# Performance work log

Measured on AMD Instinct MI355X. Metric: run time of the kernel, lower is better.

## Reference

```python
import math, functools
import jax, jax.numpy as jnp
from jax import lax

D_MODEL = 1024
BATCH = 8
SEQ = 2048
DEPTH = 1
DEC_BATCH = 32
DEC_SEQ = 8
PAST_LEN = 8192
PAGE_SIZE = 128

N_HEADS = 8
N_KV_HEADS = 2
HEAD_DIM = 64
GROUP = N_HEADS // N_KV_HEADS
ATTN_WIDTH = N_HEADS * HEAD_DIM
KV_WIDTH = N_KV_HEADS * HEAD_DIM
ATTN_SCALE = HEAD_DIM ** -0.5
N_IDX_HEADS = 4
IDX_DIM = 64
IDX_SCALE = (IDX_DIM * N_IDX_HEADS) ** -0.5
TOPK_MAX = 256
Q_BLOCK = 128
N_BUCKETS = 32
MAX_DISTANCE = 128
D_CONV = 512
CONV_WIDTH = 3
N_KEYS = 128
N_EXPERTS = N_KEYS * N_KEYS
PEER_HEADS = 8
PEER_KEY_DIM = 128
PEER_HALF = PEER_KEY_DIM // 2
PEER_TOPK_HALF = 16
PEER_TOPK = 16
PEER_BLOCK = 128
DN_ALPHA = (2 * DEPTH) ** 0.25
DN_BETA = (8 * DEPTH) ** -0.25
LN_EPS = 1e-5
MIX_WIDTHS = (ATTN_WIDTH, KV_WIDTH, KV_WIDTH, N_IDX_HEADS * IDX_DIM, N_IDX_HEADS, IDX_DIM,
              D_CONV, D_CONV, D_CONV, D_MODEL, D_MODEL)
D_MIX_IN = sum(MIX_WIDTHS)


def layer_norm(x, g, b):
    xf = x.astype(jnp.float32)
    mu = jnp.mean(xf, axis=-1, keepdims=True)
    var = jnp.mean(jnp.square(xf - mu), axis=-1, keepdims=True)
    return ((xf - mu) * lax.rsqrt(var + LN_EPS)).astype(x.dtype) * g + b


def split_columns(proj):
    parts, start = [], 0
    for w in MIX_WIDTHS:
        parts.append(proj[..., start:start + w])
        start += w
    return parts


def t5_bucket(dist):
    n = jnp.maximum(dist, 0)
    max_exact = N_BUCKETS // 2
    nf = jnp.maximum(n, 1).astype(jnp.float32)
    large = max_exact + (jnp.log(nf / max_exact) / math.log(MAX_DISTANCE / max_exact)
                         * (N_BUCKETS - max_exact)).astype(jnp.int32)
    large = jnp.minimum(large, N_BUCKETS - 1)
    return jnp.where(n < max_exact, n, large)


def indexer_scores(qi, wi, ki, q_pos, k_pos):
    dots = jnp.einsum('bqhd,bld->bqhl', qi, ki).astype(jnp.float32)
    s = jnp.einsum('bqhl,bqh->bql', jax.nn.relu(dots), wi.astype(jnp.float32)) * IDX_SCALE
    mask = k_pos[None, :] <= q_pos[:, None]
    return jnp.where(mask[None], s, -jnp.inf)


def sparse_attend(q, kg, vg, q_pos, sel, rel_bias):
    logits = jnp.einsum('bqgrd,bqkgd->bqgrk', q, kg).astype(jnp.float32) * ATTN_SCALE
    dist = q_pos[None, :, None] - sel
    bias = rel_bias[t5_bucket(dist)]
    bias = bias.reshape(*sel.shape, N_KV_HEADS, GROUP).transpose(0, 1, 3, 4, 2)
    logits = jnp.where((dist >= 0)[:, :, None, None, :], logits + bias.astype(jnp.float32), -jnp.inf)
    p = jax.nn.softmax(logits, axis=-1).astype(vg.dtype)
    o = jnp.einsum('bqgrk,bqkgd->bqgrd', p, vg)
    return o.reshape(o.shape[0], o.shape[1], ATTN_WIDTH)


def attn_prompt(q, k, v, qi, wi, ki, rel_bias):
    B, S = q.shape[0], q.shape[1]
    n_sel = min(TOPK_MAX, S // 4)
    nblk = S // Q_BLOCK
    k_pos = jnp.arange(S)

    def block(args):
        qb, qib, wib, q_pos = args
        scores = indexer_scores(qib, wib, ki, q_pos, k_pos)
        _, sel = lax.top_k(scores, n_sel)
        kg = jax.vmap(lambda kk, ii: kk[ii])(k, sel)
        vg = jax.vmap(lambda vv, ii: vv[ii])(v, sel)
        return sparse_attend(qb, kg, vg, q_pos, sel, rel_bias)

    def to_blocks(a):
        return jnp.swapaxes(a.reshape(B, nblk, Q_BLOCK, *a.shape[2:]), 0, 1)

    pos = jnp.arange(S).reshape(nblk, Q_BLOCK)
    out = lax.map(block, (to_blocks(q), to_blocks(qi), to_blocks(wi), pos))
    return jnp.swapaxes(out, 0, 1).reshape(B, S, ATTN_WIDTH)


def gather_paged(pool, page_table, new_rows, sel):
    B, T, K = sel.shape
    past = page_table.shape[1] * PAGE_SIZE
    is_past = sel < past
    p = jnp.minimum(sel, past - 1)
    phys = jnp.take_along_axis(page_table, (p // PAGE_SIZE).reshape(B, T * K), axis=1).reshape(B, T, K)
    from_past = pool[phys, p % PAGE_SIZE]
    j = jnp.clip(sel - past, 0, new_rows.shape[1] - 1)
    from_new = jax.vmap(lambda n, i: n[i])(new_rows, j)
    return jnp.where(is_past[..., None, None], from_past, from_new)


def attn_sample(q, k_new, v_new, qi, wi, ki_new, cache_k, cache_v, cache_ki, page_table, rel_bias):
    B, T = q.shape[0], q.shape[1]
    past = page_table.shape[1] * PAGE_SIZE
    L = past + T
    n_sel = min(TOPK_MAX, L // 4)
    ki_past = cache_ki[page_table].reshape(B, past, IDX_DIM)
    ki_all = jnp.concatenate([ki_past, ki_new], axis=1)
    q_pos = past + jnp.arange(T)
    scores = indexer_scores(qi, wi, ki_all, q_pos, jnp.arange(L))
    _, sel = lax.top_k(scores, n_sel)
    kg = gather_paged(cache_k, page_table, k_new, sel)
    vg = gather_paged(cache_v, page_table, v_new, sel)
    return sparse_attend(q, kg, vg, q_pos, sel, rel_bias)


def short_conv(bg, cg, xin, prev, conv_w, conv_b):
    u = cg * xin
    up = jnp.concatenate([prev, u], axis=1)
    T = u.shape[1]
    y = conv_b + sum(up[:, j:j + T] * conv_w[j] for j in range(CONV_WIDTH))
    return bg * y, up[:, up.shape[1] - (CONV_WIDTH - 1):]


def peer_ffn(h, wq, k1, k2, u_tab, v_tab):
    lead = h.shape[:-1]
    hf = h.reshape(-1, D_MODEL)
    n = hf.shape[0]
    hf = jnp.pad(hf, ((0, (-n) % PEER_BLOCK), (0, 0)))

    def block(hb):
        q = (hb @ wq).reshape(-1, PEER_HEADS, 2, PEER_HALF)
        s1 = jnp.einsum('nhd,kd->nhk', q[:, :, 0], k1).astype(jnp.float32)
        s2 = jnp.einsum('nhd,kd->nhk', q[:, :, 1], k2).astype(jnp.float32)
        v1, i1 = lax.top_k(s1, PEER_TOPK_HALF)
        v2, i2 = lax.top_k(s2, PEER_TOPK_HALF)
        cand = (v1[..., :, None] + v2[..., None, :]).reshape(*v1.shape[:-1], -1)
        cidx = (i1[..., :, None] * N_KEYS + i2[..., None, :]).reshape(*i1.shape[:-1], -1)
        sv, si = lax.top_k(cand, PEER_TOPK)
        eidx = jnp.take_along_axis(cidx, si, axis=-1)
        g = jax.nn.softmax(sv, axis=-1)
        a = jnp.einsum('nd,nhkd->nhk', hb, u_tab[eidx])
        act = (jax.nn.gelu(a.astype(jnp.float32)) * g).astype(hb.dtype)
        return jnp.einsum('nhk,nhkd->nd', act, v_tab[eidx])

    out = lax.map(block, hf.reshape(-1, PEER_BLOCK, D_MODEL))
    return out.reshape(-1, D_MODEL)[:n].reshape(*lead, D_MODEL)


def decoder_layer(x, c, prev_conv, attn_fn, w_ada, b_ada, w_in, conv_w, conv_b, w_o_attn, w_o_conv,
                  w_out, ln1_g, ln1_b, ln2_g, ln2_b, peer_wq, peer_k1, peer_k2, peer_u, peer_v):
    B, T = x.shape[0], x.shape[1]
    mod = (c @ w_ada + b_ada)[:, None, :]
    sh1, sc1, g1, sh2, sc2, g2 = jnp.split(mod, 6, axis=-1)
    h = x * (1 + sc1) + sh1
    q, k, v, qi, wi, ki, bg, cg, xin, ga, gb = split_columns(h @ w_in)
    q = q.reshape(B, T, N_KV_HEADS, GROUP, HEAD_DIM)
    k = k.reshape(B, T, N_KV_HEADS, HEAD_DIM)
    v = v.reshape(B, T, N_KV_HEADS, HEAD_DIM)
    qi = qi.reshape(B, T, N_IDX_HEADS, IDX_DIM)
    o_attn = attn_fn(q, k, v, qi, wi, ki)
    o_conv, conv_state = short_conv(bg, cg, xin, prev_conv, conv_w, conv_b)
    merged = jax.nn.sigmoid(ga) * (o_attn @ w_o_attn) + jax.nn.sigmoid(gb) * (o_conv @ w_o_conv)
    x = layer_norm(DN_ALPHA * x + g1 * (merged @ w_out), ln1_g, ln1_b)
    h2 = x * (1 + sc2) + sh2
    x = layer_norm(DN_ALPHA * x + g2 * peer_ffn(h2, peer_wq, peer_k1, peer_k2, peer_u, peer_v), ln2_g, ln2_b)
    return x, k, v, ki, conv_state


def setup_inputs(seed: int = 0) -> dict:
    key = jax.random.key(seed)
    ks = jax.random.split(key, 32)
    f32 = jnp.float32

    def nrm(k, shape, s=1.0):
        return jax.random.normal(k, shape, f32) * s

    n_pages = PAST_LEN // PAGE_SIZE
    n_used = DEC_BATCH * n_pages
    n_pool = n_used + max(1, n_used // 4)
    page_table = jax.random.permutation(ks[0], n_pool)[:n_used].reshape(DEC_BATCH, n_pages).astype(jnp.int32)
    return {
        "x_prompt": nrm(ks[1], (BATCH, SEQ, D_MODEL)),
        "x_sample": nrm(ks[2], (DEC_BATCH, DEC_SEQ, D_MODEL)),
        "c_prompt": nrm(ks[3], (BATCH, D_MODEL)),
        "c_sample": nrm(ks[4], (DEC_BATCH, D_MODEL)),
        "cache_k": nrm(ks[5], (DEPTH, n_pool, PAGE_SIZE, N_KV_HEADS, HEAD_DIM)),
        "cache_v": nrm(ks[6], (DEPTH, n_pool, PAGE_SIZE, N_KV_HEADS, HEAD_DIM)),
        "cache_kidx": nrm(ks[7], (DEPTH, n_pool, PAGE_SIZE, IDX_DIM)),
        "state_conv": nrm(ks[8], (DEPTH, DEC_BATCH, CONV_WIDTH - 1, D_CONV)),
        "page_table": page_table,
        "rel_bias": nrm(ks[9], (N_BUCKETS, N_HEADS), 0.5),
        "w_ada": nrm(ks[10], (DEPTH, D_MODEL, 6 * D_MODEL), 0.5 * D_MODEL ** -0.5),
        "b_ada": nrm(ks[11], (DEPTH, 6 * D_MODEL), 0.01),
        "w_in": nrm(ks[12], (DEPTH, D_MODEL, D_MIX_IN), D_MODEL ** -0.5),
        "conv_w": nrm(ks[13], (DEPTH, CONV_WIDTH, D_CONV), CONV_WIDTH ** -0.5),
        "conv_b": nrm(ks[14], (DEPTH, D_CONV), 0.01),
        "w_o_attn": nrm(ks[15], (DEPTH, ATTN_WIDTH, D_MODEL), DN_BETA * ATTN_WIDTH ** -0.5),
        "w_o_conv": nrm(ks[16], (DEPTH, D_CONV, D_MODEL), DN_BETA * D_CONV ** -0.5),
        "w_out": nrm(ks[17], (DEPTH, D_MODEL, D_MODEL), DN_BETA * D_MODEL ** -0.5),
        "ln1_g": 1.0 + nrm(ks[18], (DEPTH, D_MODEL), 0.02),
        "ln1_b": nrm(ks[19], (DEPTH, D_MODEL), 0.02),
        "ln2_g": 1.0 + nrm(ks[20], (DEPTH, D_MODEL), 0.02),
        "ln2_b": nrm(ks[21], (DEPTH, D_MODEL), 0.02),
        "peer_wq": nrm(ks[22], (DEPTH, D_MODEL, PEER_HEADS * PEER_KEY_DIM), D_MODEL ** -0.5),
        "peer_k1": nrm(ks[23], (DEPTH, N_KEYS, PEER_HALF), PEER_HALF ** -0.5),
        "peer_k2": nrm(ks[24], (DEPTH, N_KEYS, PEER_HALF), PEER_HALF ** -0.5),
        "peer_u": nrm(ks[25], (DEPTH, N_EXPERTS, D_MODEL), D_MODEL ** -0.5),
        "peer_v": nrm(ks[26], (DEPTH, N_EXPERTS, D_MODEL), DN_BETA * (PEER_HEADS * PEER_TOPK) ** -0.5),
    }


def reference(x_prompt, x_sample, c_prompt, c_sample, cache_k, cache_v, cache_kidx, state_conv, page_table,
              rel_bias, w_ada, b_ada, w_in, conv_w, conv_b, w_o_attn, w_o_conv, w_out, ln1_g, ln1_b,
              ln2_g, ln2_b, peer_wq, peer_k1, peer_k2, peer_u, peer_v):
    xp, xs = x_prompt, x_sample
    kp_l, vp_l, kip_l, cp_l, ks_l, vs_l, kis_l, cs_l = [], [], [], [], [], [], [], []
    for l in range(DEPTH):
        lw = (w_ada[l], b_ada[l], w_in[l], conv_w[l], conv_b[l], w_o_attn[l], w_o_conv[l], w_out[l],
              ln1_g[l], ln1_b[l], ln2_g[l], ln2_b[l], peer_wq[l], peer_k1[l], peer_k2[l], peer_u[l], peer_v[l])
        prev0 = jnp.zeros((xp.shape[0], CONV_WIDTH - 1, D_CONV), xp.dtype)
        fn_p = functools.partial(attn_prompt, rel_bias=rel_bias)
# ... rest of the reference not shown
```

## Files before the change

kernel.hip:

```cpp
#include <hip/hip_runtime.h>
#include <cstdio>
#include <cstdint>

#ifndef N_LAUNCHES
#define N_LAUNCHES 1
#endif

typedef unsigned short bf16_t;
typedef short bf16x8 __attribute__((ext_vector_type(8)));
typedef float f32x4 __attribute__((ext_vector_type(4)));
typedef float f32x16 __attribute__((ext_vector_type(16)));
typedef unsigned u32x4 __attribute__((ext_vector_type(4)));
typedef unsigned u32x2 __attribute__((ext_vector_type(2)));
#define LAS __attribute__((address_space(3)))

constexpr int D = 1024, NB_P = 8, SEQ = 2048, NB_S = 32, TS = 8, PAST = 8192, PAGE = 128, NPAGES = 64;
constexpr int NTP = NB_P * SEQ;
constexpr int NTS = NB_S * TS;
constexpr int NT = NTP + NTS;
constexpr int NMIX = 4676, NMIXP = 4736;
constexpr int C_Q = 0, C_K = 512, C_V = 640, C_QI = 768, C_KI = 1024, C_BG = 1088, C_CG = 1600, C_XIN = 2112, C_GA = 2624, C_GB = 3648, C_WI = 4672;
constexpr int NSEL = 256;
constexpr float ATTN_SCALE = 0.125f, IDX_SCALE = 0.0625f;
constexpr float DN_ALPHA = 1.189207115002721f, LN_EPS = 1e-5f;
// ... 1194 lines not shown
        auto fetch = [&](int m) {
#pragma unroll
            for (int d = 0; d < 3; ++d) { const int mm = (m - d >= 0) ? m - d : 0; n_cg[d] = *(const u32x4*)(F.PROJ + (size_t)mm * NMIXP + C_CG + c0); n_xi[d] = *(const u32x4*)(F.PROJ + (size_t)mm * NMIXP + C_XIN + c0); }
            n_bg = *(const u32x4*)(F.PROJ + (size_t)m * NMIXP + C_BG + c0);
        };
        { const int m = F.bid * 8 + F.wave; fetch(m < NT ? m : 0); }
        for (int m = F.bid * 8 + F.wave; m < NT; m += stride) {
            u32x4 cg[3], xi[3]; const u32x4 bg = n_bg;
#pragma unroll
            for (int d = 0; d < 3; ++d) { cg[d] = n_cg[d]; xi[d] = n_xi[d]; }
            fetch(m + stride < NT ? m + stride : m);
            int t, T_, bsm; if (m < NTP) { t = m & 2047; T_ = SEQ; bsm = m >> 11; } else { t = (m - NTP) & 7; T_ = TS; bsm = (m - NTP) >> 3; }
            float u[3][8];
#pragma unroll
            for (int d = 0; d < 3; ++d) {
                if (t - d >= 0) {
#pragma unroll
                    for (int e = 0; e < 4; ++e) { u[d][2 * e] = bflo(cg[d][e]) * bflo(xi[d][e]); u[d][2 * e + 1] = bfhi(cg[d][e]) * bfhi(xi[d][e]); }
                } else if (m >= NTP) {
                    const float* pv = F.state_conv + ((size_t)bsm * 2 + (2 + t - d)) * 512 + c0;
#pragma unroll
                    for (int e = 0; e < 8; ++e) u[d][e] = pv[e];
                } else {
#pragma unroll
                    for (int e = 0; e < 8; ++e) u[d][e] = 0.f;
                }
            }
            float y[8];
#pragma unroll
            for (int e = 0; e < 8; ++e) {
                const float yy = cbv[e] + cw0[e] * u[2][e] + cw1[e] * u[1][e] + cw2[e] * u[0][e];
                const float bgv = (e & 1) ? bfhi(bg[e >> 1]) : bflo(bg[e >> 1]);
                y[e] = bgv * yy;
            }
            *(u32x4*)(F.OCONV + (size_t)m * 512 + c0) = (u32x4){cvt_pk_bf16(y[0], y[1]), cvt_pk_bf16(y[2], y[3]), cvt_pk_bf16(y[4], y[5]), cvt_pk_bf16(y[6], y[7])};
            if (t >= T_ - 2) {
                float* o = (m < NTP ? F.out + O_CP : F.out + O_CS) + ((size_t)bsm * 2 + (t - (T_ - 2))) * 512 + c0;
                const int rowi = (m < NTP) ? bsm * 2 + (t - (T_ - 2)) : 2 * NB_P + bsm * 2 + (t - (T_ - 2));
                const float* cx = (const float*)(F.ws + WS_CGX) + (size_t)rowi * 1024 + c0;
                const f32x4 ca = *(const f32x4*)cx, cb2 = *(const f32x4*)(cx + 4), xa = *(const f32x4*)(cx + 512), xb = *(const f32x4*)(cx + 516);
                *(f32x4*)o = ca * xa; *(f32x4*)(o + 4) = cb2 * xb;
            }
        }
    }
}

#define P5_EPI(A1, A2) { \
            const f32x4 va = ACC4(A1), vc = ACC4(A2); \
            const u32x2 ga = *(const u32x2*)(F.PROJ + (size_t)m * NMIXP + C_GA + n), gb = *(const u32x2*)(F.PROJ + (size_t)m * NMIXP + C_GB + n); \
            f32x4 o; \
            o[0] = sigmoidf_(bflo(ga[0])) * va[0] + sigmoidf_(bflo(gb[0])) * vc[0]; \
            o[1] = sigmoidf_(bfhi(ga[0])) * va[1] + sigmoidf_(bfhi(gb[0])) * vc[1]; \
            o[2] = sigmoidf_(bflo(ga[1])) * va[2] + sigmoidf_(bflo(gb[1])) * vc[2]; \
            o[3] = sigmoidf_(bfhi(ga[1])) * va[3] + sigmoidf_(bfhi(gb[1])) * vc[3]; \
            *(u32x2*)(F.MERGED + (size_t)m * D + n) = pk4(o); }
struct P5aBody {
    const Frame* Fp;
    __device__ __forceinline__ void operator()(int m, int n, const f32x4 v) const { *(u32x2*)(Fp->MERGED + (size_t)m * D + n) = pk4(v); }
};
struct P5bBody {
    const Frame* Fp;
    __device__ __forceinline__ void operator()(int m, int n, const f32x4 v) const {
        const Frame& F = *Fp;
        const u32x2 ga = *(const u32x2*)(F.PROJ + (size_t)m * NMIXP + C_GA + n), gb = *(const u32x2*)(F.PROJ + (size_t)m * NMIXP + C_GB + n);
        const u32x2 pa = *(const u32x2*)(F.MERGED + (size_t)m * D + n);
        const f32x4 o = (f32x4){sigmoidf_(bflo(ga[0])) * bflo(pa[0]) + sigmoidf_(bflo(gb[0])) * v[0], sigmoidf_(bfhi(ga[0])) * bfhi(pa[0]) + sigmoidf_(bfhi(gb[0])) * v[1],
                                sigmoidf_(bflo(ga[1])) * bflo(pa[1]) + sigmoidf_(bflo(gb[1])) * v[2], sigmoidf_(bfhi(ga[1])) * bfhi(pa[1]) + sigmoidf_(bfhi(gb[1])) * v[3]};
        *(u32x2*)(F.MERGED + (size_t)m * D + n) = pk4(o);
    }
};
__device__ __forceinline__ void p5_gemm_merge(const Frame& F) {
    {
        pg8::StaticOrder S; S.init(NTP, D, F.G, F.bid);
        { pg8::Gemm g{F.OATT, F.WOA, NTP, D, 512}; pg8::EpiRC<P5aBody> E{P5aBody{&F}}; pg8::gemm_phase<pg8::EpiRC<P5aBody>, pg8::StaticOrder, true, true>(F.lds, g, S, E); }
        asm volatile("s_waitcnt vmcnt(0)" ::: "memory"); __syncthreads();
        { pg8::Gemm g{F.OCONV, F.WOC, NTP, D, 512}; pg8::EpiRC<P5bBody> E{P5bBody{&F}}; pg8::gemm_phase<pg8::EpiRC<P5bBody>, pg8::StaticOrder, true, true>(F.lds, g, S, E); }
    }
    for (int sl = F.bid; sl < NTS / 8 * (D / BN); sl += F.G) {
        const int m0 = NTP + (sl >> 3) * 8, n0 = (sl & 7) * BN;
        f32x16 s1[1][1], s2[1][1];
        gemm_slice8(F, s1, F.OATT, 512, F.WOA, 512, 512, m0, n0);
        gemm_slice8(F, s2, F.OCONV, 512, F.WOC, 512, 512, m0, n0);
        SLICE_EPI_LOOP(P5_EPI(s1, s2))
    }
}
#define P6_EPI(A1) { \
            const f32x4 v = ACC4(A1); \
            const f32x4 xv = *(const f32x4*)(x_row(F, m) + n); \
            const f32x4 g1 = *(const f32x4*)(F.MOD + (size_t)mod_row(m) * 6144 + 2048 + n); \
            *(f32x4*)(F.T1 + (size_t)m * D + n) = xv * DN_ALPHA + g1 * v; }
struct P6Body {
    const Frame* Fp;
    __device__ __forceinline__ void operator()(int m, int n, const f32x4 v) const {
        const Frame& F = *Fp;
        const f32x4 xv = *(const f32x4*)(F.x_p + (size_t)m * D + n);
        const f32x4 g1 = *(const f32x4*)(F.MOD + (size_t)(m >> 11) * 6144 + 2048 + n);
        *(f32x4*)(F.T1 + (size_t)m * D + n) = xv * DN_ALPHA + g1 * v;
    }
};
__device__ __forceinline__ void p6_gemm_out(const Frame& F) {
    {
        pg8::Gemm g{F.MERGED, F.WOUT, NTP, D, D}; pg8::StaticOrder S; S.init(NTP, D, F.G, F.bid);
        pg8::EpiRC<P6Body> E{P6Body{&F}}; pg8::gemm_phase<pg8::EpiRC<P6Body>, pg8::StaticOrder, true, true>(F.lds, g, S, E);
    }
    for (int sl = F.bid; sl < NTS / 8 * (D / BN); sl += F.G) {
        const int m0 = NTP + (sl >> 3) * 8, n0 = (sl & 7) * BN;
        f32x16 s1[1][1];
        gemm_slice8(F, s1, F.MERGED, D, F.WOUT, D, D, m0, n0);
        SLICE_EPI_LOOP(P6_EPI(s1))
    }
}
__device__ __forceinline__ void p7_ln1(const Frame& F) {
    f32x4 lg[4], lb[4];
#pragma unroll
    for (int i = 0; i < 4; ++i) { const int e = (i >> 1) * 512 + F.lane * 8 + (i & 1) * 4; lg[i] = *(const f32x4*)(F.ln1_g + e); lb[i] = *(const f32x4*)(F.ln1_b + e); }
    const int stride = F.G * 8;
    f32x4 vn[4], scn[4], shn[4];
    {
        const int m = F.bid * 8 + F.wave; const float* mr = F.MOD + (size_t)mod_row(m < NT ? m : 0) * 6144;
#pragma unroll
        for (int i = 0; i < 4; ++i) { const int e = (i >> 1) * 512 + F.lane * 8 + (i & 1) * 4; vn[i] = *(const f32x4*)(F.T1 + (size_t)(m < NT ? m : 0) * D + e); scn[i] = *(const f32x4*)(mr + 4096 + e); shn[i] = *(const f32x4*)(mr + 3072 + e); }
    }
    for (int m = F.bid * 8 + F.wave; m < NT; m += stride) {
        float* tr = F.T1 + (size_t)m * D;
        f32x4 v[4], sc2[4], sh2[4]; float s = 0.f;
#pragma unroll
        for (int i = 0; i < 4; ++i) { v[i] = vn[i]; sc2[i] = scn[i]; sh2[i] = shn[i]; s += v[i][0] + v[i][1] + v[i][2] + v[i][3]; }
        {
            const int mn = (m + stride < NT) ? m + stride : m; const float* mrn = F.MOD + (size_t)mod_row(mn) * 6144;
#pragma unroll
            for (int i = 0; i < 4; ++i) { const int e = (i >> 1) * 512 + F.lane * 8 + (i & 1) * 4; vn[i] = *(const f32x4*)(F.T1 + (size_t)mn * D + e); scn[i] = *(const f32x4*)(mrn + 4096 + e); shn[i] = *(const f32x4*)(mrn + 3072 + e); }
        }
        const float mean = wave_sum(s) * (1.f / D);
        float q = 0.f;
#pragma unroll
        for (int i = 0; i < 4; ++i) { v[i] = v[i] - mean; q += v[i][0] * v[i][0] + v[i][1] * v[i][1] + v[i][2] * v[i][2] + v[i][3] * v[i][3]; }
        const float rstd = rsqrtf(wave_sum(q) * (1.f / D) + LN_EPS);
        f32x4 hv[2][2];
#pragma unroll
        for (int hlf = 0; hlf < 2; ++hlf) {
            const int e = hlf * 512 + F.lane * 8;
            f32x4 a = v[2 * hlf] * rstd * lg[2 * hlf] + lb[2 * hlf];
            f32x4 b = v[2 * hlf + 1] * rstd * lg[2 * hlf + 1] + lb[2 * hlf + 1];
            *(f32x4*)(tr + e) = a; *(f32x4*)(tr + e + 4) = b;
            const f32x4 ha = a * (sc2[2 * hlf] + 1.f) + sh2[2 * hlf];
            const f32x4 hb = b * (sc2[2 * hlf + 1] + 1.f) + sh2[2 * hlf + 1];
            *(u32x4*)(F.H2 + (size_t)m * D + e) = (u32x4){cvt_pk_bf16(ha[0], ha[1]), cvt_pk_bf16(ha[2], ha[3]), cvt_pk_bf16(hb[0], hb[1]), cvt_pk_bf16(hb[2], hb[3])};
            hv[hlf][0] = ha; hv[hlf][1] = hb;
        }
        float am = 0.f;
#pragma unroll
        for (int i = 0; i < 2; ++i)
#pragma unroll
            for (int j = 0; j < 2; ++j)
#pragma unroll
                for (int e = 0; e < 4; ++e) am = fmaxf(am, fabsf(hv[i][j][e]));
        am = wave_max(am);
        const float sc = am > 0.f ? 224.f / am : 1.f;
#pragma unroll
        for (int hlf = 0; hlf < 2; ++hlf) {
            int w0 = 0, w1 = 0;
            w0 = __builtin_amdgcn_cvt_pk_fp8_f32(hv[hlf][0][0] * sc, hv[hlf][0][1] * sc, w0, false); w0 = __builtin_amdgcn_cvt_pk_fp8_f32(hv[hlf][0][2] * sc, hv[hlf][0][3] * sc, w0, true);
            w1 = __builtin_amdgcn_cvt_pk_fp8_f32(hv[hlf][1][0] * sc, hv[hlf][1][1] * sc, w1, false); w1 = __builtin_amdgcn_cvt_pk_fp8_f32(hv[hlf][1][2] * sc, hv[hlf][1][3] * sc, w1, true);
            *(u32x2*)(F.ws + WS_H8 + (size_t)m * D + hlf * 512 + F.lane * 8) = (u32x2){(unsigned)w0, (unsigned)w1};
        }
        if (F.lane == 0) ((float*)(F.ws + WS_SH))[m] = am > 0.f ? am * (1.f / 224.f) : 1.f;
    }
}
struct P8Body {
    const Frame* Fp;
    __device__ __forceinline__ void operator()(int m, int n, const f32x4 v) const { *(u32x2*)(Fp->QP + (size_t)m * D + n) = pk4(v); }
};
__device__ __forceinline__ void p8_gemm_q(const Frame& F) {
    {
        pg8::Gemm g{F.H2, F.WQ, NTP, D, D}; pg8::StaticOrder S; S.init(NTP, D, F.G, F.bid);
        pg8::EpiRC<P8Body> E{P8Body{&F}}; pg8::gemm_phase<pg8::EpiRC<P8Body>, pg8::StaticOrder, true, true>(F.lds, g, S, E);
    }
    for (int sl = F.bid; sl < NTS / 8 * (D / BN); sl += F.G) {
        const int m0 = NTP + (sl >> 3) * 8, n0 = (sl & 7) * BN;
        f32x16 s1[1][1];
        gemm_slice8(F, s1, F.H2, D, F.WQ, D, D, m0, n0);
        SLICE_EPI_LOOP({ *(u32x2*)(F.QP + (size_t)m * D + n) = pk4(ACC4(s1)); })
    }
}
__device__ __forceinline__ void p9_row_top16(LAS float* row, LAS float* TV, LAS unsigned char* TI, int slot) {
    float gm[16];
#pragma unroll
    for (int gidx = 0; gidx < 16; ++gidx) {
        float m = row[gidx * 8];
#pragma unroll
        for (int k = 1; k < 8; ++k) m = fmaxf(m, row[gidx * 8 + k]);
        gm[gidx] = m;
    }
#pragma unroll 1
    for (int p = 0; p < 16; ++p) {
        float best = gm[0]; int bg = 0;
#pragma unroll
        for (int gidx = 1; gidx < 16; ++gidx) { const bool gt = gm[gidx] > best; best = gt ? gm[gidx] : best; bg = gt ? gidx : bg; }
        float v[8];
#pragma unroll
        for (int k = 0; k < 8; ++k) v[k] = row[bg * 8 + k];
        int bk = 7;
#pragma unroll
        for (int k = 6; k >= 0; --k) bk = (v[k] == best) ? k : bk;
        float nm = -INFINITY;
#pragma unroll
        for (int k = 0; k < 8; ++k) nm = fmaxf(nm, (k == bk) ? -INFINITY : v[k]);
        row[bg * 8 + bk] = -INFINITY;
#pragma unroll
        for (int gidx = 0; gidx < 16; ++gidx) gm[gidx] = (gidx == bg) ? nm : gm[gidx];
        TV[slot * 17 + p] = best; TI[slot * 17 + p] = (unsigned char)(bg * 8 + bk);
    }
}
__device__ __forceinline__ void p9_pair_top16(const Frame& F, LAS const float* TV, LAS const unsigned char* TI, int r1, int r2, int tok, int head) {
    float c[16];
    { const float v20 = TV[r2];
#pragma unroll
      for (int i = 0; i < 16; ++i) c[i] = TV[r1 + i] + v20; }
    unsigned long long ptrs = 0ull;
    float sv[16]; int se[16];
#pragma unroll
    for (int p = 0; p < 16; ++p) {
        float best = c[0]; int bi = 0;
#pragma unroll
        for (int i = 1; i < 16; ++i) { const bool gt = c[i] > best; best = gt ? c[i] : best; bi = gt ? i : bi; }
        const int bj = (int)((ptrs >> (4 * bi)) & 15ull);
        sv[p] = best; se[p] = (int)TI[r1 + bi] * 128 + (int)TI[r2 + bj];
        const float nv = (bj < 15) ? TV[r1 + bi] + TV[r2 + bj + 1] : -INFINITY;
        ptrs += (bj < 15) ? (1ull << (4 * bi)) : 0ull;
#pragma unroll
        for (int i = 0; i < 16; ++i) c[i] = (i == bi) ? nv : c[i];
    }
    const float mx0 = sv[0]; float den = 0.f;
#pragma unroll
    for (int p = 0; p < 16; ++p) { sv[p] = __expf(sv[p] - mx0); den += sv[p]; }
    const float dinv = 1.f / den;
    int* eo = F.EIDX + (size_t)tok * NEXP_SEL + head * 16; float* go = F.GW + (size_t)tok * NEXP_SEL + head * 16;
#pragma unroll
    for (int p = 0; p < 16; ++p) { eo[p] = se[p]; go[p] = sv[p] * dinv; }
}
constexpr int PR_ROW = 129, PR_ROWS = 256 + 4;
__device__ __forceinline__ void p9_route(const Frame& F) {
    LAS float* SC = (LAS float*)F.lds;
    LAS float* TV = (LAS float*)(F.lds + PR_ROWS * PR_ROW * 4);
    LAS unsigned char* TI = (LAS unsigned char*)(F.lds + PR_ROWS * PR_ROW * 4 + PR_ROWS * 17 * 4);
    const int lane = F.lane, r = lane & 31, h = lane >> 5;
    const int nunits = (NTP / 32) * 2;
    int k = 0;
    for (int it = F.bid; it < nunits; it += F.G, ++k) {
        const int tok0 = (it >> 1) * 32, hg = it & 1;
        const int ts = NTP + F.bid + F.G * (k >> 2), kh = k & 3;
        const bool has_s = ts < NT;
        __syncthreads();
        {
            const int head = hg * 4 + (F.wave >> 1), half = F.wave & 1;
            const bf16_t* KK = half ? F.K2 : F.K1;
            bf16x8 Bq[4], Bs[4];
#pragma unroll
            for (int s = 0; s < 4; ++s) Bq[s] = *(const bf16x8*)(F.QP + (size_t)(tok0 + r) * D + head * 128 + half * 64 + s * 16 + h * 8);
            const bool swave = has_s && F.wave < 4;
            if (swave) {
#pragma unroll
                for (int s = 0; s < 4; ++s) Bs[s] = *(const bf16x8*)(F.QP + (size_t)ts * D + (2 * kh + (F.wave >> 1)) * 128 + half * 64 + s * 16 + h * 8);
            }
#pragma unroll
            for (int kt = 0; kt < 4; ++kt) {
                f32x16 c, cs;
#pragma unroll
                for (int e = 0; e < 16; ++e) { c[e] = 0.f; cs[e] = 0.f; }
#pragma unroll
                for (int s = 0; s < 4; ++s) {
                    const bf16x8 Ak = *(const bf16x8*)(KK + (size_t)(kt * 32 + r) * 64 + s * 16 + h * 8);
                    c = __builtin_amdgcn_mfma_f32_32x32x16_bf16(Ak, Bq[s], c, 0, 0, 0);
                    if (swave) cs = __builtin_amdgcn_mfma_f32_32x32x16_bf16(Ak, Bs[s], cs, 0, 0, 0);
                }
#pragma unroll
                for (int e = 0; e < 16; ++e) { const int key = kt * 32 + (e & 3) + 8 * (e >> 2) + 4 * h; SC[(r * 8 + F.wave) * PR_ROW + key] = c[e]; }
                if (swave && r == 0) {
#pragma unroll
                    for (int e = 0; e < 16; ++e) { const int key = kt * 32 + (e & 3) + 8 * (e >> 2) + 4 * h; SC[(256 + F.wave) * PR_ROW + key] = cs[e]; }
                }
            }
        }
        __syncthreads();
        if (F.tid < 256 || (has_s && F.tid < 260)) p9_row_top16(SC + F.tid * PR_ROW, TV, TI, F.tid);
        __syncthreads();
        if (F.tid < 128) {
            const int tk = F.tid >> 2, hs = F.tid & 3;
            const int r1 = (tk * 8 + hs * 2) * 17;
            p9_pair_top16(F, TV, TI, r1, r1 + 17, tok0 + tk, hg * 4 + hs);
        } else if (has_s && F.tid < 130) {
            const int hs = F.tid - 128;
            const int r1 = (256 + hs * 2) * 17;
            p9_pair_top16(F, TV, TI, r1, r1 + 17, ts, 2 * kh + hs);
        }
    }
}

constexpr int TPW = 65, PAIRS_MAX = 9 * 128, PK = 4;
constexpr int P10_HROW = 1024 + 64;
constexpr int P10_H = 0;
constexpr int P10_SH = 32 * P10_HROW;
constexpr int P10_HIST = P10_SH + 128;
typedef int i32x8 __attribute__((ext_vector_type(8)));
__device__ __forceinline__ void p10_peer(const Frame& F) {
    const int lane = F.lane, w = F.wave;
    unsigned char* ws = F.ws;
    const unsigned char* PU8 = ws + WS_PU8; const unsigned char* PV8 = ws + WS_PV8;
    const float* SU = (const float*)(ws + WS_SU); const float* SV = (const float*)(ws + WS_SV);
    const unsigned char* H8 = ws + WS_H8; const float* SH = (const float*)(ws + WS_SH);
  for (int blk = F.bid; blk < NT / TPW; blk += F.G) {
    const int tok0 = blk * TPW;
    LAS unsigned* hist = (LAS unsigned*)(F.lds + P10_HIST) + w * 128;
    LAS float* SHl = (LAS float*)(F.lds + P10_SH);
    unsigned* SE0 = (unsigned*)(ws + WS_SE) + ((size_t)blk * 8 + w) * PAIRS_MAX;
    float* SG0 = (float*)(ws + WS_SG) + ((size_t)blk * 8 + w) * PAIRS_MAX;
    const int ntok = (w == 0) ? 9 : 8;
    const int r16 = lane & 15, q4 = lane >> 4;
#pragma unroll 1
    for (int pass = 0; pass < 3; ++pass) {
        const int kbase = pass * PK, nk = (ntok - kbase < PK) ? (ntok - kbase > 0 ? ntok - kbase : 0) : PK, npairs = nk * 128;
        __syncthreads();
        for (int c = F.tid; c < 32 * 64; c += NTHREADS) {
            const int row = c >> 6, tl = 32 * pass + row;
            if (tl < TPW) *(LAS u32x4*)(F.lds + P10_H + row * P10_HROW + (c & 63) * 16) = *(const u32x4*)(H8 + (size_t)(tok0 + tl) * D + (size_t)(c & 63) * 16);
        }
        if (F.tid < 32 && 32 * pass + F.tid < TPW) SHl[F.tid] = SH[tok0 + 32 * pass + F.tid];
        __syncthreads();
        if (nk <= 0) continue;
        unsigned* SE = SE0 + pass * (PK * 128); float* SG = SG0 + pass * (PK * 128);
        hist[lane] = 0u; hist[lane + 64] = 0u;
        int ex[8];
#pragma unroll
        for (int i = 0; i < 8; ++i) {
            const int p = lane + 64 * i;
            ex[i] = -1;
            if (p < npairs) { ex[i] = F.EIDX[(size_t)(tok0 + w + 8 * (kbase + (p >> 7))) * NEXP_SEL + (p & 127)]; atomicAdd((unsigned*)&hist[ex[i] >> 7], 1u); }
        }
        {
            const unsigned c0 = hist[2 * lane], c1 = hist[2 * lane + 1];
            unsigned incl = c0 + c1;
#pragma unroll
            for (int o = 1; o < 64; o <<= 1) { const unsigned t = __shfl_up(incl, o); if (lane >= o) incl += t; }
            const unsigned excl = incl - (c0 + c1);
            hist[2 * lane] = excl; hist[2 * lane + 1] = excl + c0;
        }
#pragma unroll
        for (int i = 0; i < 8; ++i) {
            const int p = lane + 64 * i;
            if (p < npairs) {
                const unsigned pos = atomicAdd((unsigned*)&hist[ex[i] >> 7], 1u);
                SE[pos] = (unsigned)ex[i] | ((unsigned)(p >> 7) << 14);
                SG[pos] = F.GW[(size_t)(tok0 + w + 8 * (kbase + (p >> 7))) * NEXP_SEL + (p & 127)];
            }
        }
        asm volatile("s_waitcnt vmcnt(0)" ::: "memory");
        f32x4 acc[16];
#pragma unroll
        for (int c = 0; c < 16; ++c) acc[c] = (f32x4){0.f, 0.f, 0.f, 0.f};
        const int ngr = npairs >> 4;
        const unsigned char* up = PU8 + q4 * 16;
        const unsigned char* vp = PV8 + lane * 8;
        int wr = (int)SE[r16]; float gr = SG[r16];
        int wrn = (int)SE[(ngr > 1 ? 16 : 0) + r16]; float grn = SG[(ngr > 1 ? 16 : 0) + r16];
        u32x4 U[8]; u32x2 V[16]; float suv, svv;
        {
            const int er = wr & 16383;
#pragma unroll
            for (int t = 0; t < 8; ++t) U[t] = *(const u32x4*)(up + (size_t)er * 512 + t * 64);
            suv = SU[er]; svv = SV[er];
        }
#pragma unroll
        for (int k = 0; k < 16; ++k) V[k] = *(const u32x2*)(vp + (size_t)(__builtin_amdgcn_readlane(wr, k) & 16383) * 512);
#pragma unroll 1
        for (int gi = 0; gi < ngr; ++gi) {
            const int sr = wr >> 14;
            LAS const unsigned char* hr = F.lds + P10_H + (w + 8 * sr) * P10_HROW + q4 * 16;
            const float shv = SHl[w + 8 * sr];
            f32x4 C0 = {0.f, 0.f, 0.f, 0.f}, C1 = {0.f, 0.f, 0.f, 0.f};
#pragma unroll
            for (int t = 0; t < 8; ++t) {
                const u32x4 h0 = *(LAS const u32x4*)(hr + t * 128), h1 = *(LAS const u32x4*)(hr + t * 128 + 64);
                const i32x8 Aop = {(int)h0[0], (int)h0[1], (int)h0[2], (int)h0[3], (int)h1[0], (int)h1[1], (int)h1[2], (int)h1[3]};
                const i32x8 Bop = {(int)U[t][0], (int)U[t][1], (int)U[t][2], (int)U[t][3], 0, 0, 0, 0};
                if (t & 1) C1 = __builtin_amdgcn_mfma_scale_f32_16x16x128_f8f6f4(Aop, Bop, C1, 0, 4, 0, 0x7f7f7f7f, 0, 0x7f7f7f7f);
                else       C0 = __builtin_amdgcn_mfma_scale_f32_16x16x128_f8f6f4(Aop, Bop, C0, 0, 4, 0, 0x7f7f7f7f, 0, 0x7f7f7f7f);
            }
            C0 = C0 + C1;
            const int rsel = lane & 3;
            const float dv = (rsel == 0 ? C0[0] : (rsel == 1 ? C0[1] : (rsel == 2 ? C0[2] : C0[3]))) * (suv * shv);
            const int actv = __float_as_int(gelu_tanh(dv) * (gr * svv));
            {
                const int er = wrn & 16383;
#pragma unroll
                for (int t = 0; t < 8; ++t) U[t] = *(const u32x4*)(up + (size_t)er * 512 + t * 64);
                suv = SU[er]; svv = SV[er];
            }
            const int g2 = (gi + 2 < ngr) ? gi + 2 : 0;
            const int wr2 = (int)SE[g2 * 16 + r16]; const float gr2 = SG[g2 * 16 + r16];
#pragma unroll
            for (int k = 0; k < 16; ++k) {
                const float actk = __int_as_float(__builtin_amdgcn_readlane(actv, 16 * (k >> 2) + k));
                const int slot = __builtin_amdgcn_readlane(wr, k) >> 14;
                const float aw = (slot == (lane & 3)) ? actk : 0.f;
                const u32x2 vv = V[k];
                V[k] = *(const u32x2*)(vp + (size_t)(__builtin_amdgcn_readlane(wrn, k) & 16383) * 512);
#define P10_VSTEP(J) { const f32x2_t tv = __builtin_amdgcn_cvt_scalef32_pk_f32_fp4(vv[(J) >> 2], 1.0f, (J) & 3); \
                       acc[2 * (J)] = __builtin_amdgcn_mfma_f32_4x4x1f32(aw, tv[0], acc[2 * (J)], 0, 0, 0); \
                       acc[2 * (J) + 1] = __builtin_amdgcn_mfma_f32_4x4x1f32(aw, tv[1], acc[2 * (J) + 1], 0, 0, 0); }
                P10_VSTEP(0) P10_VSTEP(1) P10_VSTEP(2) P10_VSTEP(3) P10_VSTEP(4) P10_VSTEP(5) P10_VSTEP(6) P10_VSTEP(7)
#undef P10_VSTEP
            }
            wr = wrn; gr = grn; wrn = wr2; grn = gr2;
        }
        float x1v[PK][16];
#pragma unroll
        for (int k = 0; k < PK; ++k) {
            const int m = tok0 + w + 8 * (kbase + (k < nk ? k : 0));
#pragma unroll
            for (int c = 0; c < 16; ++c) x1v[k][c] = F.T1[(size_t)m * D + c * 64 + lane];
        }
#pragma unroll
        for (int k = 0; k < PK; ++k) {
            if (k >= nk) continue;
            const int m = tok0 + w + 8 * (kbase + k);
            const float* mr = F.MOD + (size_t)mod_row(m) * 6144 + 5120;
            float tv[16]; float s = 0.f;
#pragma unroll
            for (int c = 0; c < 16; ++c) { const float t = x1v[k][c] * DN_ALPHA + mr[c * 64 + lane] * acc[c][k]; tv[c] = t; s += t; }
            const float mean = wave_sum(s) * (1.f / D);
            float q = 0.f;
#pragma unroll
            for (int c = 0; c < 16; ++c) { tv[c] -= mean; q += tv[c] * tv[c]; }
            const float rstd = rsqrtf(wave_sum(q) * (1.f / D) + LN_EPS);
            float* yo = (m < NTP) ? F.out + O_YP + (size_t)m * D : F.out + O_YS + (size_t)(m - NTP) * D;
#pragma unroll
            for (int c = 0; c < 16; ++c) yo[c * 64 + lane] = tv[c] * rstd * F.ln2_g[c * 64 + lane] + F.ln2_b[c * 64 + lane];
        }
    }
  }
}

constexpr int N_PHASES = 11;
__global__ void __launch_bounds__(NTHREADS, 2) fwd_kernel(Args args) {
    extern __shared__ __attribute__((aligned(16))) unsigned char lds_raw[];
    Frame F;
    F.lds = (LAS unsigned char*)lds_raw;
    F.tid = threadIdx.x; F.lane = F.tid & 63; F.wave = __builtin_amdgcn_readfirstlane(F.tid >> 6); F.G = gridDim.x; F.bid = blockIdx.x;
    F.x_p = (const float*)args.in[0]; F.x_s = (const float*)args.in[1]; F.c_p = (const float*)args.in[2]; F.c_s = (const float*)args.in[3];
    F.cache_k = (const float*)args.in[4]; F.cache_v = (const float*)args.in[5]; F.cache_ki = (const float*)args.in[6]; F.state_conv = (const float*)args.in[7];
    F.page_table = (const int*)args.in[8]; F.rel_bias = (const float*)args.in[9]; F.w_ada = (const float*)args.in[10]; F.b_ada = (const float*)args.in[11];
    F.w_in = (const float*)args.in[12]; F.conv_w = (const float*)args.in[13]; F.conv_b = (const float*)args.in[14]; F.w_o_attn = (const float*)args.in[15];
    F.w_o_conv = (const float*)args.in[16]; F.w_out = (const float*)args.in[17]; F.ln1_g = (const float*)args.in[18]; F.ln1_b = (const float*)args.in[19];
    F.ln2_g = (const float*)args.in[20]; F.ln2_b = (const float*)args.in[21]; F.peer_wq = (const float*)args.in[22]; F.peer_k1 = (const float*)args.in[23];
    F.peer_k2 = (const float*)args.in[24]; F.peer_u = (const float*)args.in[25]; F.peer_v = (const float*)args.in[26];
    F.out = args.out;
    unsigned char* ws = args.ws; F.ws = ws;
    F.MOD = (float*)(ws + WS_MOD); F.WIN = (bf16_t*)(ws + WS_WIN); F.WOA = (bf16_t*)(ws + WS_WOA); F.WOC = (bf16_t*)(ws + WS_WOC);
    F.WOUT = (bf16_t*)(ws + WS_WOUT); F.WQ = (bf16_t*)(ws + WS_WQ); F.K1 = (bf16_t*)(ws + WS_K1); F.K2 = (bf16_t*)(ws + WS_K2);
    F.PU = (bf16_t*)(ws + WS_PU); F.PV = (bf16_t*)(ws + WS_PV); F.H1 = (bf16_t*)(ws + WS_H1); F.PROJ = (bf16_t*)(ws + WS_PROJ);
    F.WI = (float*)(ws + WS_WI); F.SEL = (int*)(ws + WS_SEL); F.OATT = (bf16_t*)(ws + WS_OATT); F.OCONV = (bf16_t*)(ws + WS_OCONV);
    F.MERGED = (bf16_t*)(ws + WS_MERGED); F.T1 = (float*)(ws + WS_T1); F.H2 = (bf16_t*)(ws + WS_H2); F.QP = (bf16_t*)(ws + WS_QP);
    F.EIDX = (int*)(ws + WS_EIDX); F.GW = (float*)(ws + WS_GW);
    volatile LAS unsigned* misc = (volatile LAS unsigned*)(F.lds + LDS_MISC);
    if (F.tid < 16) misc[F.tid] = 0u;
    __syncthreads();
    XcdBarrier bar; bar.bar = (unsigned*)(ws + WS_CTL); bar.x = 0; bar.st = misc;
    const int lo = args.ph_lo, hi = args.ph_hi;
    if (hi - lo > 1) bar = xcd_barrier_post((unsigned*)(ws + WS_CTL), misc);
#define IN(k) (lo <= (k) && (k) < hi)
#define SEAM(k) do { if (IN(k) && IN((k) + 1)) xcd_barrier(bar); } while (0)
    if (IN(0)) p0_prologue(F);       SEAM(0);
    if (IN(1)) p1_modulate(F);       SEAM(1);
    if (IN(2)) p2_gemm_in(F);        SEAM(2);
    if (IN(3)) p3_index(F);          SEAM(3);
    if (IN(4)) p4_attention(F);      SEAM(4);
    if (IN(5)) p5_gemm_merge(F);     SEAM(5);
    if (IN(6)) p6_gemm_out(F);       SEAM(6);
    if (IN(7)) p7_ln1(F);            SEAM(7);
    if (IN(8)) p8_gemm_q(F);         SEAM(8);
    if (IN(9)) p9_route(F);          SEAM(9);
    if (IN(10)) p10_peer(F);
#undef IN
#undef SEAM
}

extern "C" void kernel_launch(void* const* d_in, const int* in_sizes, int n_in, void* d_out, int out_size, void* d_ws, size_t ws_size, hipStream_t stream) {
    static int grid = 0;
    if (grid == 0) {
        if (n_in != 27 || (size_t)out_size != O_END || ws_size < WS_END) { fprintf(stderr, "kernel_launch: unexpected shapes (n_in %d out %d ws %zu)\n", n_in, out_size, ws_size); grid = -1; return; }
        int dev = 0, cus = 0;
        if (hipGetDevice(&dev) != hipSuccess || hipDeviceGetAttribute(&cus, hipDeviceAttributeMultiprocessorCount, dev) != hipSuccess) { grid = -1; return; }
        if (hipFuncSetAttribute((const void*)fwd_kernel, hipFuncAttributeMaxDynamicSharedMemorySize, LDS_BYTES) != hipSuccess) { fprintf(stderr, "kernel_launch: hipFuncSetAttribute failed\n"); grid = -1; return; }
        (void)hipGetLastError();
        grid = cus < 256 ? cus : 256;
    }
    if (grid < 0) return;
    (void)hipMemsetAsync((char*)d_ws + WS_CTL, 0, CTL_ZERO_BYTES, stream);
    Args a{};
    for (int i = 0; i < 27; ++i) a.in[i] = d_in[i];
    a.out = (float*)d_out; a.ws = (unsigned char*)d_ws;
#if N_LAUNCHES == 1
    a.ph_lo = 0; a.ph_hi = N_PHASES;
    hipLaunchKernelGGL(fwd_kernel, dim3(grid), dim3(NTHREADS), LDS_BYTES, stream, a);
#else
    for (int p = 0; p < N_PHASES; ++p) { a.ph_lo = p; a.ph_hi = p + 1; hipLaunchKernelGGL(fwd_kernel, dim3(grid), dim3(NTHREADS), LDS_BYTES, stream, a); }
#endif
}
```

Baseline: 1.385 ms.

## Move PEER sorted expert lists to LDS and hand-pipeline U/V loads with vmcnt

The per-wave sorted expert/gate lists in the PEER phase now live in LDS instead of a global workspace, which removes a global write/read round trip and its vmcnt wait. The U and V expert-row loads become inline-asm global loads with explicit s_waitcnt vmcnt counters, so each V row is consumed and the next group's row is issued in a software pipeline. The goal is tighter latency hiding across groups. The hand-counted vmcnt values are fragile: if the compiler emits extra memory ops, the counts can be wrong and the results incorrect. The change also uses more LDS.

```diff
diff --git a/kernel.hip b/kernel.hip
--- a/kernel.hip
+++ b/kernel.hip
@@ -1520,6 +1520,7 @@
 constexpr int P10_H = 0;
 constexpr int P10_SH = 32 * P10_HROW;
 constexpr int P10_HIST = P10_SH + 128;
+constexpr int P10_LIST = P10_HIST + 8 * 128 * 4;
 typedef int i32x8 __attribute__((ext_vector_type(8)));
 __device__ __forceinline__ void p10_peer(const Frame& F) {
     const int lane = F.lane, w = F.wave;
@@ -1531,8 +1532,7 @@
     const int tok0 = blk * TPW;
     LAS unsigned* hist = (LAS unsigned*)(F.lds + P10_HIST) + w * 128;
     LAS float* SHl = (LAS float*)(F.lds + P10_SH);
-    unsigned* SE0 = (unsigned*)(ws + WS_SE) + ((size_t)blk * 8 + w) * PAIRS_MAX;
-    float* SG0 = (float*)(ws + WS_SG) + ((size_t)blk * 8 + w) * PAIRS_MAX;
+    LAS unsigned* SE = (LAS unsigned*)(F.lds + P10_LIST) + w * 1024; LAS float* SG = (LAS float*)(SE + 512);
     const int ntok = (w == 0) ? 9 : 8;
     const int r16 = lane & 15, q4 = lane >> 4;
 #pragma unroll 1
@@ -1546,7 +1546,6 @@
         if (F.tid < 32 && 32 * pass + F.tid < TPW) SHl[F.tid] = SH[tok0 + 32 * pass + F.tid];
         __syncthreads();
         if (nk <= 0) continue;
-        unsigned* SE = SE0 + pass * (PK * 128); float* SG = SG0 + pass * (PK * 128);
         hist[lane] = 0u; hist[lane + 64] = 0u;
         int ex[8];
 #pragma unroll
@@ -1572,29 +1571,44 @@
                 SG[pos] = F.GW[(size_t)(tok0 + w + 8 * (kbase + (p >> 7))) * NEXP_SEL + (p & 127)];
             }
         }
-        asm volatile("s_waitcnt vmcnt(0)" ::: "memory");
+        asm volatile("s_waitcnt vmcnt(0) lgkmcnt(0)" ::: "memory");
+        __builtin_amdgcn_wave_barrier();
         f32x4 acc[16];
 #pragma unroll
         for (int c = 0; c < 16; ++c) acc[c] = (f32x4){0.f, 0.f, 0.f, 0.f};
         const int ngr = npairs >> 4;
         const unsigned char* up = PU8 + q4 * 16;
-        const unsigned char* vp = PV8 + lane * 8;
+        const int voff = lane * 8;
+        u32x4 U[8]; u32x2 V[16]; float suv = 0.f, svv = 0.f;
+#pragma unroll
+        for (int t = 0; t < 8; ++t) U[t] = (u32x4){0u, 0u, 0u, 0u};
+#pragma unroll
+        for (int k = 0; k < 16; ++k) V[k] = (u32x2){0u, 0u};
+#define P10_LOAD_U(WR) { const int er_ = (WR) & 16383; const unsigned char* ua_ = up + (size_t)er_ * 512; const float* sa_ = SU + er_; const float* sb_ = SV + er_; \
+            asm volatile("global_load_dwordx4 %0, %1, off" : "+v"(U[0]) : "v"(ua_)); \
+            asm volatile("global_load_dwordx4 %0, %1, off offset:64" : "+v"(U[1]) : "v"(ua_)); \
+            asm volatile("global_load_dwordx4 %0, %1, off offset:128" : "+v"(U[2]) : "v"(ua_)); \
+            asm volatile("global_load_dwordx4 %0, %1, off offset:192" : "+v"(U[3]) : "v"(ua_)); \
+            asm volatile("global_load_dwordx4 %0, %1, off offset:256" : "+v"(U[4]) : "v"(ua_)); \
+            asm volatile("global_load_dwordx4 %0, %1, off offset:320" : "+v"(U[5]) : "v"(ua_)); \
+            asm volatile("global_load_dwordx4 %0, %1, off offset:384" : "+v"(U[6]) : "v"(ua_)); \
+            asm volatile("global_load_dwordx4 %0, %1, off offset:448" : "+v"(U[7]) : "v"(ua_)); \
+            asm volatile("global_load_dword %0, %1, off" : "+v"(suv) : "v"(sa_)); \
+            asm volatile("global_load_dword %0, %1, off" : "+v"(svv) : "v"(sb_)); }
+#define P10_LOAD_V(K, WR) { const unsigned char* ra_ = PV8 + (size_t)(__builtin_amdgcn_readlane((WR), (K)) & 16383) * 512; \
+            asm volatile("global_load_dwordx2 %0, %1, %2" : "+v"(V[K]) : "v"(voff), "s"(ra_)); }
         int wr = (int)SE[r16]; float gr = SG[r16];
-        int wrn = (int)SE[(ngr > 1 ? 16 : 0) + r16]; float grn = SG[(ngr > 1 ? 16 : 0) + r16];
-        u32x4 U[8]; u32x2 V[16]; float suv, svv;
-        {
-            const int er = wr & 16383;
-#pragma unroll
-            for (int t = 0; t < 8; ++t) U[t] = *(const u32x4*)(up + (size_t)er * 512 + t * 64);
-            suv = SU[er]; svv = SV[er];
-        }
-#pragma unroll
-        for (int k = 0; k < 16; ++k) V[k] = *(const u32x2*)(vp + (size_t)(__builtin_amdgcn_readlane(wr, k) & 16383) * 512);
+        P10_LOAD_U(wr)
+        P10_LOAD_V(0, wr) P10_LOAD_V(1, wr) P10_LOAD_V(2, wr) P10_LOAD_V(3, wr) P10_LOAD_V(4, wr) P10_LOAD_V(5, wr) P10_LOAD_V(6, wr) P10_LOAD_V(7, wr)
+        P10_LOAD_V(8, wr) P10_LOAD_V(9, wr) P10_LOAD_V(10, wr) P10_LOAD_V(11, wr) P10_LOAD_V(12, wr) P10_LOAD_V(13, wr) P10_LOAD_V(14, wr) P10_LOAD_V(15, wr)
 #pragma unroll 1
         for (int gi = 0; gi < ngr; ++gi) {
+            const int gn = (gi + 1 < ngr) ? gi + 1 : 0;
+            const int wrn = (int)SE[gn * 16 + r16]; const float grn = SG[gn * 16 + r16];
             const int sr = wr >> 14;
             LAS const unsigned char* hr = F.lds + P10_H + (w + 8 * sr) * P10_HROW + q4 * 16;
             const float shv = SHl[w + 8 * sr];
+            asm volatile("s_waitcnt vmcnt(16)" : "+v"(U[0]), "+v"(U[1]), "+v"(U[2]), "+v"(U[3]), "+v"(U[4]), "+v"(U[5]), "+v"(U[6]), "+v"(U[7]), "+v"(suv), "+v"(svv));
             f32x4 C0 = {0.f, 0.f, 0.f, 0.f}, C1 = {0.f, 0.f, 0.f, 0.f};
 #pragma unroll
             for (int t = 0; t < 8; ++t) {
@@ -1608,29 +1622,28 @@
             const int rsel = lane & 3;
             const float dv = (rsel == 0 ? C0[0] : (rsel == 1 ? C0[1] : (rsel == 2 ? C0[2] : C0[3]))) * (suv * shv);
             const int actv = __float_as_int(gelu_tanh(dv) * (gr * svv));
-            {
-                const int er = wrn & 16383;
-#pragma unroll
-                for (int t = 0; t < 8; ++t) U[t] = *(const u32x4*)(up + (size_t)er * 512 + t * 64);
-                suv = SU[er]; svv = SV[er];
-            }
-            const int g2 = (gi + 2 < ngr) ? gi + 2 : 0;
-            const int wr2 = (int)SE[g2 * 16 + r16]; const float gr2 = SG[g2 * 16 + r16];
-#pragma unroll
-            for (int k = 0; k < 16; ++k) {
-                const float actk = __int_as_float(__builtin_amdgcn_readlane(actv, 16 * (k >> 2) + k));
-                const int slot = __builtin_amdgcn_readlane(wr, k) >> 14;
-                const float aw = (slot == (lane & 3)) ? actk : 0.f;
-                const u32x2 vv = V[k];
-                V[k] = *(const u32x2*)(vp + (size_t)(__builtin_amdgcn_readlane(wrn, k) & 16383) * 512);
+            P10_LOAD_U(wrn)
 #define P10_VSTEP(J) { const f32x2_t tv = __builtin_amdgcn_cvt_scalef32_pk_f32_fp4(vv[(J) >> 2], 1.0f, (J) & 3); \
                        acc[2 * (J)] = __builtin_amdgcn_mfma_f32_4x4x1f32(aw, tv[0], acc[2 * (J)], 0, 0, 0); \
                        acc[2 * (J) + 1] = __builtin_amdgcn_mfma_f32_4x4x1f32(aw, tv[1], acc[2 * (J) + 1], 0, 0, 0); }
-                P10_VSTEP(0) P10_VSTEP(1) P10_VSTEP(2) P10_VSTEP(3) P10_VSTEP(4) P10_VSTEP(5) P10_VSTEP(6) P10_VSTEP(7)
+#define P10_VPAIR(K) { const float actk = __int_as_float(__builtin_amdgcn_readlane(actv, 16 * ((K) >> 2) + (K))); \
+                       const int slot = __builtin_amdgcn_readlane(wr, (K)) >> 14; \
+                       const float aw = (slot == (lane & 3)) ? actk : 0.f; \
+                       asm volatile("s_waitcnt vmcnt(25)" : "+v"(V[K])); \
+                       const u32x2 vv = V[K]; \
+                       P10_VSTEP(0) P10_VSTEP(1) P10_VSTEP(2) P10_VSTEP(3) P10_VSTEP(4) P10_VSTEP(5) P10_VSTEP(6) P10_VSTEP(7) \
+                       P10_LOAD_V(K, wrn) }
+            P10_VPAIR(0) P10_VPAIR(1) P10_VPAIR(2) P10_VPAIR(3) P10_VPAIR(4) P10_VPAIR(5) P10_VPAIR(6) P10_VPAIR(7)
+            P10_VPAIR(8) P10_VPAIR(9) P10_VPAIR(10) P10_VPAIR(11) P10_VPAIR(12) P10_VPAIR(13) P10_VPAIR(14) P10_VPAIR(15)
+#undef P10_VPAIR
 #undef P10_VSTEP
-            }
-            wr = wrn; gr = grn; wrn = wr2; grn = gr2;
-        }
+            wr = wrn; gr = grn;
+        }
+        asm volatile("s_waitcnt vmcnt(0)" : "+v"(U[0]), "+v"(U[1]), "+v"(U[2]), "+v"(U[3]), "+v"(U[4]), "+v"(U[5]), "+v"(U[6]), "+v"(U[7]), "+v"(suv), "+v"(svv),
+                     "+v"(V[0]), "+v"(V[1]), "+v"(V[2]), "+v"(V[3]), "+v"(V[4]), "+v"(V[5]), "+v"(V[6]), "+v"(V[7]),
+                     "+v"(V[8]), "+v"(V[9]), "+v"(V[10]), "+v"(V[11]), "+v"(V[12]), "+v"(V[13]), "+v"(V[14]), "+v"(V[15]));
+#undef P10_LOAD_U
+#undef P10_LOAD_V
         float x1v[PK][16];
 #pragma unroll
         for (int k = 0; k < PK; ++k) {
```

After: 1.359 ms. Within noise of the previous version (-1.9%).
